# Performance work log

Hardware: AMD Instinct MI355X
Metric: run time of the kernel (lower is better)

The kernel has to match this reference:

```python
import jax, jax.numpy as jnp
from jax import lax

D_MODEL = 4096
BATCH = 1
SEQ = 8192
DEPTH = 2
DEC_BATCH = 8
DEC_SEQ = 64
PAST_LEN = 4096

CHUNK = 64
WINDOW = 128
WIN_CHUNKS = WINDOW // CHUNK
ATTN_WIDTH = D_MODEL // 2
POOL_WIDTH = D_MODEL - ATTN_WIDTH
HEAD_DIM = 64
N_HEADS = ATTN_WIDTH // HEAD_DIM
N_KV_HEADS = N_HEADS // 8
GROUP = N_HEADS // N_KV_HEADS
KV_WIDTH = N_KV_HEADS * HEAD_DIM
POOL_WINDOWS = (2, 4, 8, 16)
N_POOL_GROUPS = len(POOL_WINDOWS)
POOL_GROUP_WIDTH = POOL_WIDTH // N_POOL_GROUPS
POOL_STATE = max(POOL_WINDOWS) - 1
IN_WIDTH = ATTN_WIDTH + 2 * KV_WIDTH + POOL_WIDTH
N_MEM = 256
MEM_HEADS = 4
MEM_HEAD_DIM = 128
MEM_WIDTH = MEM_HEADS * MEM_HEAD_DIM
D_FF = -(-8 * D_MODEL // (3 * 256)) * 256
EPS = 1e-6
NEG_INF = -1e30


def rms_norm(x, g):
    xf = x.astype(jnp.float32)
    y = xf * lax.rsqrt(jnp.mean(xf * xf, axis=-1, keepdims=True) + EPS)
    return (y * g.astype(jnp.float32)).astype(x.dtype)


def alibi_slopes():
    return 2.0 ** (-8.0 * jnp.arange(1, N_HEADS + 1, dtype=jnp.float32) / N_HEADS)


def chunk_band_mask(q_pos, k_pos):
    qc = q_pos[:, :, None] // CHUNK
    kc = k_pos[:, None, :] // CHUNK
    return (k_pos[:, None, :] >= 0) & (kc <= qc) & (kc >= qc - WIN_CHUNKS)


def sink_attention(q, k, v, q_pos, k_pos, sinks):
    f32 = jnp.float32
    s = jnp.einsum('bnqhgd,bnkhd->bnhgqk', q.astype(f32), k.astype(f32)) * (HEAD_DIM ** -0.5)
    dist = jnp.abs(q_pos[:, :, None] - k_pos[:, None, :]).astype(f32)
    slopes = alibi_slopes().reshape(N_KV_HEADS, GROUP, 1, 1)
    s = s - slopes * dist[None, :, None, None]
    s = jnp.where(chunk_band_mask(q_pos, k_pos)[None, :, None, None], s, NEG_INF)
    sink = sinks.astype(f32).reshape(N_KV_HEADS, GROUP, 1, 1)
    m = jnp.maximum(jnp.max(s, axis=-1, keepdims=True), sink)
    p = jnp.exp(s - m)
    denom = jnp.sum(p, axis=-1, keepdims=True) + jnp.exp(sink - m)
    o = jnp.einsum('bnhgqk,bnkhd->bnqhgd', p / denom, v.astype(f32))
    return o.astype(q.dtype)


def band_blocks(k):
    B, T = k.shape[:2]
    nC = T // CHUNK
    kp = jnp.pad(k, ((0, 0), (WINDOW, 0), (0, 0), (0, 0)))
    kp = kp.reshape(B, nC + WIN_CHUNKS, CHUNK, N_KV_HEADS, HEAD_DIM)
    return jnp.concatenate([kp[:, j:j + nC] for j in range(WIN_CHUNKS + 1)], axis=2)


def split_mixer_input(h, w_in, q_gain, k_gain):
    B, T, _ = h.shape
    z = h @ w_in
    q = rms_norm(z[..., :ATTN_WIDTH].reshape(B, T, N_KV_HEADS, GROUP, HEAD_DIM), q_gain)
    k = rms_norm(z[..., ATTN_WIDTH:ATTN_WIDTH + KV_WIDTH].reshape(B, T, N_KV_HEADS, HEAD_DIM), k_gain)
    v = z[..., ATTN_WIDTH + KV_WIDTH:ATTN_WIDTH + 2 * KV_WIDTH].reshape(B, T, N_KV_HEADS, HEAD_DIM)
    u = z[..., ATTN_WIDTH + 2 * KV_WIDTH:]
    return q, k, v, u


def swa_prompt(q, k, v, sinks):
    B, T = q.shape[:2]
    nC = T // CHUNK
    q_pos = jnp.arange(T, dtype=jnp.int32).reshape(nC, CHUNK)
    k_pos = (jnp.arange(nC, dtype=jnp.int32)[:, None] * CHUNK - WINDOW
             + jnp.arange(WINDOW + CHUNK, dtype=jnp.int32)[None, :])
    o = sink_attention(q.reshape(B, nC, CHUNK, N_KV_HEADS, GROUP, HEAD_DIM),
                       band_blocks(k), band_blocks(v), q_pos, k_pos, sinks)
    return o.reshape(B, T, ATTN_WIDTH), k[:, -WINDOW:], v[:, -WINDOW:]


def swa_sample(q, k, v, ck, cv, sinks):
    B, T = q.shape[:2]
    kf = jnp.concatenate([ck.astype(k.dtype), k], axis=1)
    vf = jnp.concatenate([cv.astype(v.dtype), v], axis=1)
    q_pos = (PAST_LEN + jnp.arange(T, dtype=jnp.int32))[None]
    k_pos = (PAST_LEN - WINDOW + jnp.arange(WINDOW + T, dtype=jnp.int32))[None]
    o = sink_attention(q[:, None], kf[:, None], vf[:, None], q_pos, k_pos, sinks)
    return o.reshape(B, T, ATTN_WIDTH), kf[:, -WINDOW:], vf[:, -WINDOW:]


def multi_scale_pool(ext, pos, w_pool, pool_scale):
    B = ext.shape[0]
    T = pos.shape[0]
    xf = ext.astype(jnp.float32)
    cs = jnp.concatenate([jnp.zeros_like(xf[:, :1]), jnp.cumsum(xf, axis=1)], axis=1)
    end = cs[:, POOL_STATE + 1:]
    cur = xf[:, POOL_STATE:]
    outs = []
    for g, w in enumerate(POOL_WINDOWS):
        sl = slice(g * POOL_GROUP_WIDTH, (g + 1) * POOL_GROUP_WIDTH)
        win_sum = end[..., sl] - cs[:, POOL_STATE + 1 - w:POOL_STATE + 1 - w + T, sl]
        cnt = jnp.minimum(pos + 1, w).astype(jnp.float32)[None, :, None]
        outs.append(win_sum / cnt - cur[..., sl])
    d = jnp.stack(outs, axis=2)
    y = jnp.einsum('btgc,gcd->btgd', d, w_pool.astype(jnp.float32)).reshape(B, T, POOL_WIDTH)
    return (y * pool_scale.astype(jnp.float32)).astype(ext.dtype)


def memory_kv(mem, g_mem, w_k, w_v, k_gain):
    B = mem.shape[0]
    hm = rms_norm(mem, g_mem)
    k = rms_norm((hm @ w_k).reshape(B, N_MEM, MEM_HEADS, MEM_HEAD_DIM), k_gain)
    v = (hm @ w_v).reshape(B, N_MEM, MEM_HEADS, MEM_HEAD_DIM)
    return k, v


def cross_attention(h, mk, mv, w_q, q_gain, w_o):
    B, T, _ = h.shape
    q = rms_norm((h @ w_q).reshape(B, T, MEM_HEADS, MEM_HEAD_DIM), q_gain)
    s = jnp.einsum('bthd,bmhd->bhtm', q.astype(jnp.float32), mk.astype(jnp.float32)) * (MEM_HEAD_DIM ** -0.5)
    p = jax.nn.softmax(s, axis=-1)
    o = jnp.einsum('bhtm,bmhd->bthd', p, mv.astype(jnp.float32)).reshape(B, T, MEM_WIDTH)
    return o.astype(h.dtype) @ w_o


def swiglu(h, w_gate, w_up, w_down):
    return (jax.nn.silu(h @ w_gate) * (h @ w_up)) @ w_down


def setup_inputs(seed: int = 0) -> dict:
    key = jax.random.key(seed)
    ks = jax.random.split(key, 32)

    def nrm(k, shape, scale=1.0):
        return jax.random.normal(k, shape, dtype=jnp.float32) * scale

    def gain(k, shape):
        return 1.0 + 0.02 * jax.random.normal(k, shape, dtype=jnp.float32)

    return {
        "x_prompt": nrm(ks[0], (BATCH, SEQ, D_MODEL)),
        "x_sample": nrm(ks[1], (DEC_BATCH, DEC_SEQ, D_MODEL)),
        "cache_attn_k": nrm(ks[2], (DEPTH, DEC_BATCH, WINDOW, N_KV_HEADS, HEAD_DIM)),
        "cache_attn_v": nrm(ks[3], (DEPTH, DEC_BATCH, WINDOW, N_KV_HEADS, HEAD_DIM)),
        "state_pool": nrm(ks[4], (DEPTH, DEC_BATCH, POOL_STATE, POOL_WIDTH)),
        "cache_mem_k": nrm(ks[5], (DEPTH, DEC_BATCH, N_MEM, MEM_HEADS, MEM_HEAD_DIM)),
        "cache_mem_v": nrm(ks[6], (DEPTH, DEC_BATCH, N_MEM, MEM_HEADS, MEM_HEAD_DIM)),
        "mem_prompt": nrm(ks[7], (BATCH, N_MEM, D_MODEL)),
        "g_mix": gain(ks[8], (DEPTH, D_MODEL)),
        "w_in": nrm(ks[9], (DEPTH, D_MODEL, IN_WIDTH), D_MODEL ** -0.5),
        "q_norm": gain(ks[10], (DEPTH, HEAD_DIM)),
        "k_norm": gain(ks[11], (DEPTH, HEAD_DIM)),
        "attn_sinks": nrm(ks[12], (DEPTH, N_HEADS), 0.5),
        "w_pool": nrm(ks[13], (DEPTH, N_POOL_GROUPS, POOL_GROUP_WIDTH, POOL_GROUP_WIDTH), POOL_GROUP_WIDTH ** -0.5),
        "pool_scale": gain(ks[14], (DEPTH, POOL_WIDTH)),
        "w_out": nrm(ks[15], (DEPTH, D_MODEL, D_MODEL), D_MODEL ** -0.5),
        "g_cross": gain(ks[16], (DEPTH, D_MODEL)),
        "g_mem": gain(ks[17], (DEPTH, D_MODEL)),
        "w_q_mem": nrm(ks[18], (DEPTH, D_MODEL, MEM_WIDTH), D_MODEL ** -0.5),
        "w_k_mem": nrm(ks[19], (DEPTH, D_MODEL, MEM_WIDTH), D_MODEL ** -0.5),
        "w_v_mem": nrm(ks[20], (DEPTH, D_MODEL, MEM_WIDTH), D_MODEL ** -0.5),
        "q_norm_mem": gain(ks[21], (DEPTH, MEM_HEAD_DIM)),
        "k_norm_mem": gain(ks[22], (DEPTH, MEM_HEAD_DIM)),
        "w_o_mem": nrm(ks[23], (DEPTH, MEM_WIDTH, D_MODEL), MEM_WIDTH ** -0.5),
        "g_ffn": gain(ks[24], (DEPTH, D_MODEL)),
        "w_gate": nrm(ks[25], (DEPTH, D_MODEL, D_FF), D_MODEL ** -0.5),
        "w_up": nrm(ks[26], (DEPTH, D_MODEL, D_FF), D_MODEL ** -0.5),
        "w_down": nrm(ks[27], (DEPTH, D_FF, D_MODEL), D_FF ** -0.5),
    }


def reference(x_prompt, x_sample, cache_attn_k, cache_attn_v, state_pool, cache_mem_k, cache_mem_v, mem_prompt,
              g_mix, w_in, q_norm, k_norm, attn_sinks, w_pool, pool_scale, w_out,
              g_cross, g_mem, w_q_mem, w_k_mem, w_v_mem, q_norm_mem, k_norm_mem, w_o_mem,
              g_ffn, w_gate, w_up, w_down):
    T_p = x_prompt.shape[1]
    T_s = x_sample.shape[1]
    pos_p = jnp.arange(T_p, dtype=jnp.int32)
    pos_s = PAST_LEN + jnp.arange(T_s, dtype=jnp.int32)
    xp, xs = x_prompt, x_sample
    ak_p, av_p, pl_p, mk_p, mv_p = [], [], [], [], []
    ak_s, av_s, pl_s = [], [], []
    for l in range(DEPTH):
        q, k, v, u = split_mixer_input(rms_norm(xp, g_mix[l]), w_in[l], q_norm[l], k_norm[l])
        a, nk, nv = swa_prompt(q, k, v, attn_sinks[l])
        ext = jnp.pad(u, ((0, 0), (POOL_STATE, 0), (0, 0)))
        pmix = multi_scale_pool(ext, pos_p, w_pool[l], pool_scale[l])
        xp = xp + jnp.concatenate([a, pmix], axis=-1) @ w_out[l]
        ak_p.append(nk); av_p.append(nv); pl_p.append(u[:, -POOL_STATE:])
        q, k, v, u = split_mixer_input(rms_norm(xs, g_mix[l]), w_in[l], q_norm[l], k_norm[l])
        a, nk, nv = swa_sample(q, k, v, cache_attn_k[l], cache_attn_v[l], attn_sinks[l])
        ext = jnp.concatenate([state_pool[l].astype(u.dtype), u], axis=1)
        pmix = multi_scale_pool(ext, pos_s, w_pool[l], pool_scale[l])
        xs = xs + jnp.concatenate([a, pmix], axis=-1) @ w_out[l]
        ak_s.append(nk); av_s.append(nv); pl_s.append(ext[:, -POOL_STATE:])
        mk, mv = memory_kv(mem_prompt, g_mem[l], w_k_mem[l], w_v_mem[l], k_norm_mem[l])
        mk_p.append(mk); mv_p.append(mv)
        xp = xp + cross_attention(rms_norm(xp, g_cross[l]), mk, mv, w_q_mem[l], q_norm_mem[l], w_o_mem[l])
        xs = xs + cross_attention(rms_norm(xs, g_cross[l]), cache_mem_k[l], cache_mem_v[l],
                                  w_q_mem[l], q_norm_mem[l], w_o_mem[l])
        xp = xp + swiglu(rms_norm(xp, g_ffn[l]), w_gate[l], w_up[l], w_down[l])
        xs = xs + swiglu(rms_norm(xs, g_ffn[l]), w_gate[l], w_up[l], w_down[l])
    return (xp, xs,
            jnp.stack(ak_p), jnp.stack(av_p), jnp.stack(pl_p), jnp.stack(mk_p), jnp.stack(mv_p),
            jnp.stack(ak_s), jnp.stack(av_s), jnp.stack(pl_s))
```

## Files before the change

kernel.hip:

```cpp
#include <hip/hip_runtime.h>
#include <cstdio>
#include <cstdint>

#ifndef MK_SPLIT
#define MK_SPLIT 0
#endif

#ifndef PHASE_MASK
#define PHASE_MASK 0x3fff
#endif
#define PH_ON(k) (((PHASE_MASK) >> (k)) & 1)
#ifndef PROBE_DUP
#define PROBE_DUP -1
#endif
#define REP(k) for (int rep_ = 0; rep_ < ((PROBE_DUP == (k)) ? 2 : 1); ++rep_)
#define GAS __attribute__((address_space(1)))
#define LAS __attribute__((address_space(3)))
typedef unsigned short bf16_t;
typedef short bf16x8 __attribute__((ext_vector_type(8)));
typedef short s16x4 __attribute__((ext_vector_type(4)));
typedef float f32x4 __attribute__((ext_vector_type(4)));
typedef float f32x2 __attribute__((ext_vector_type(2)));
typedef unsigned u32x4 __attribute__((ext_vector_type(4)));
typedef unsigned u32x2 __attribute__((ext_vector_type(2)));
// ... 37 lines not shown
constexpr size_t WS_CV = WS_CK + 1 * MiB;
constexpr size_t WS_SLAB = WS_CV + 1 * MiB;
constexpr size_t WS_END = WS_SLAB + 64 * MiB;
constexpr size_t WS_DUMX = WS_END, WS_DUMXB = WS_DUMX + 136 * MiB, WS_DUMSS = WS_DUMXB + 68 * MiB;
constexpr int CW_BAR = 4096;
constexpr int CW_SP = 8192;
static_assert((CW_BAR + 3456) * 4 <= (int)WS_SS && WS_SS + 7 * 8704 * 4 + 256 * 4 <= CTL_ZERO_BYTES, "control region map");

constexpr int RING_BYTES = 131072, MISC_OFF = RING_BYTES + 8192, LDS_BYTES = 147456;

#define RLX_AGENT __ATOMIC_RELAXED, __HIP_MEMORY_SCOPE_AGENT
#define LDS_WAIT() asm volatile("s_waitcnt lgkmcnt(0)" ::: "memory")
#define VM_WAIT() asm volatile("s_waitcnt vmcnt(0)" ::: "memory")
__device__ __forceinline__ unsigned cvt_pk_bf16(float lo, float hi) { unsigned r; asm volatile("v_cvt_pk_bf16_f32 %0, %1, %2" : "=v"(r) : "v"(lo), "v"(hi)); return r; }
__device__ __forceinline__ float wave_sum(float v) {
#pragma unroll
    for (int o = 1; o < 64; o <<= 1) v += __shfl_xor(v, o);
    return v;
}
__device__ __forceinline__ float ex2(float x) { return __builtin_amdgcn_exp2f(x); }
__device__ __forceinline__ float rsq(float x) { return __builtin_amdgcn_rsqf(x); }

#define XB_TMO      128
#define XB_XCNT(j)  (256  + 64 * (j))
#define XB_XSUB(j)  (1280 + 64 * (j))
#define XB_XGEN(j)  (2304 + 64 * (j))
#define XB_TOP      3328
#define XB_TOPGEN   3392
#define XCD_BAR_WORDS 3456
#define XB_SPIN_CAP (1u << 20)
__device__ __forceinline__ unsigned xb_ld(unsigned* p)              { return __hip_atomic_load(p, __ATOMIC_RELAXED, __HIP_MEMORY_SCOPE_AGENT); }
__device__ __forceinline__ unsigned xb_add(unsigned* p, unsigned v) { return __hip_atomic_fetch_add(p, v, __ATOMIC_RELAXED, __HIP_MEMORY_SCOPE_AGENT); }
__device__ __forceinline__ unsigned xb_xcc_id() { return (unsigned)__builtin_amdgcn_s_getreg((3 << 11) | 20) & 0xFu; }
#define XB_SPIN(cond, bar) do { unsigned _sp = 0; while (cond) { __builtin_amdgcn_s_sleep(1); \
    if ((++_sp & 255u) == 0u) { if (xb_ld(&(bar)[XB_TMO])) break; if (_sp > XB_SPIN_CAP) { atomicAdd(&(bar)[XB_TMO], 1u); break; } } } } while (0)
struct XcdBarrier { unsigned* bar; unsigned x; volatile LAS unsigned* st; };
__device__ __forceinline__ XcdBarrier xcd_barrier_post(unsigned* bar, volatile LAS unsigned* st) {
    XcdBarrier b; b.bar = bar; b.x = xb_xcc_id(); b.st = st;
    if (threadIdx.x == 0) (void)xb_add(&bar[XB_XCNT(b.x)], 1u);
    return b;
}
__device__ __forceinline__ void xcd_barrier_complete(unsigned* bar, unsigned x, unsigned& nloc, unsigned& nx) {
    const unsigned G = gridDim.x * gridDim.y * gridDim.z;
    unsigned sum, cnt, mine, sp = 0u;
    for (;;) {
        sum = 0u; cnt = 0u; mine = 0u;
#pragma unroll
        for (unsigned j = 0; j < 16; ++j) { const unsigned c = xb_ld(&bar[XB_XCNT(j)]); sum += c; cnt += (c > 0u) ? 1u : 0u; mine = (j == x) ? c : mine; }
        if (sum == G) break;
        __builtin_amdgcn_s_sleep(1);
        if ((++sp & 255u) == 0u) { if (xb_ld(&bar[XB_TMO])) break; if (sp > XB_SPIN_CAP) { atomicAdd(&bar[XB_TMO], 1u); break; } }
    }
    nloc = mine > 0u ? mine : 1u; nx = cnt > 0u ? cnt : 1u;
}
__device__ __forceinline__ void xcd_barrier(const XcdBarrier& b) {
    asm volatile("s_waitcnt vmcnt(0)" ::: "memory");
    __syncthreads();
    if (threadIdx.x == 0) {
        unsigned* bar = b.bar;
        __builtin_amdgcn_s_waitcnt(0);
        unsigned nloc = b.st[0], nx = b.st[1];
        if (nloc == 0u) { xcd_barrier_complete(bar, b.x, nloc, nx); b.st[0] = nloc; b.st[1] = nx; }
        const unsigned old = xb_add(&bar[XB_XSUB(b.x)], 1u);
        const unsigned gen = old / nloc;
        if (old + 1u == (gen + 1u) * nloc) {
            __builtin_amdgcn_fence(__ATOMIC_RELEASE, "agent");
            asm volatile("s_waitcnt vmcnt(0)" ::: "memory");
            const unsigned og = xb_add(&bar[XB_TOP], 1u);
            const unsigned tg = og / nx;
            if (og + 1u == (tg + 1u) * nx) xb_add(&bar[XB_TOPGEN], 1u);
            else XB_SPIN(xb_ld(&bar[XB_TOPGEN]) == tg, bar);
            __builtin_amdgcn_fence(__ATOMIC_ACQUIRE, "agent");
            xb_add(&bar[XB_XGEN(b.x)], 1u);
            asm volatile("s_waitcnt vmcnt(0)" ::: "memory");
        } else {
            XB_SPIN(xb_ld(&bar[XB_XGEN(b.x)]) == gen, bar);
            __builtin_amdgcn_fence(__ATOMIC_ACQUIRE, "agent");
            asm volatile("s_waitcnt vmcnt(0)" ::: "memory");
        }
    }
    __syncthreads();
}

#define SP_WORDS 1088
#define SP_TOP   1024
__device__ __forceinline__ void sp_arrive(const XcdBarrier& b, unsigned* c) {
    asm volatile("s_waitcnt vmcnt(0)" ::: "memory");
    __syncthreads();
    if (threadIdx.x == 0) {
        __builtin_amdgcn_s_waitcnt(0);
        const unsigned nloc = b.st[0];
        const unsigned old = xb_add(&c[64 * b.x], 1u);
        if (old + 1u == nloc) {
            __builtin_amdgcn_fence(__ATOMIC_RELEASE, "agent");
            asm volatile("s_waitcnt vmcnt(0)" ::: "memory");
            xb_add(&c[SP_TOP], 1u);
        }
    }
}

__device__ __forceinline__ void sp_wait(const XcdBarrier& b, unsigned* c) {
    if (threadIdx.x == 0) { const unsigned nx = b.st[1]; XB_SPIN(xb_ld(&c[SP_TOP]) < nx, b.bar); __builtin_amdgcn_fence(__ATOMIC_ACQUIRE, "agent"); asm volatile("s_waitcnt vmcnt(0)" ::: "memory"); }
    __syncthreads();
}

namespace pg {
constexpr int BM = 256, BK = 64, HALF = 128, HTB = HALF * BK * 2, STAGE_BYTES = 8 * HTB, NXCD = 8, WGM = 8;
constexpr int SLAB_B = 131072;
__host__ __device__ __forceinline__ int lds_byte(int r, int c) { const int st = (r >> 4) * 2 + (c >> 5), rr = r & 15, cc = c & 31, ob = rr * 64 + cc * 2; return st * 1024 + (ob ^ (((ob >> 9) & 1) << 5)); }
__host__ __device__ __forceinline__ void stage_rc(int b, int& R, int& C) { const int st = b / 1024, sb = b % 1024, swz = sb ^ (((sb >> 9) & 1) << 5); R = (st >> 1) * 16 + swz / 64; C = (st & 1) * 32 + (swz % 64) / 2; }
__host__ __device__ __forceinline__ int perm32(int rho) { const int n = rho >> 4, i = rho & 15; return 8 * (i >> 2) + 4 * n + (i & 3); }

struct Unit { int pm, pn, kind, sp, uid; };
__device__ __forceinline__ int remap(int L, int nwg) { const int q = nwg / NXCD, r = nwg % NXCD, xcd = L % NXCD, off = L / NXCD; return (xcd < r ? xcd * (q + 1) : r * (q + 1) + (xcd - r) * q) + off; }
__device__ __forceinline__ void tile_from_wgid(int wgid, int nM, int nN, int& pm, int& pn) {
    const int nig = WGM * nN, gid = wgid / nig, fm = gid * WGM, gsz = (nM - fm) < WGM ? (nM - fm) : WGM;
    pm = fm + ((wgid % nig) % gsz); pn = (wgid % nig) / gsz;
}

struct DescPlain {
    static constexpr bool SPLIT = false, HANDOFF = false; static constexpr int S = 1;
    const bf16_t* A; const bf16_t* B; int lda, ldb, nN, ntile;
    __device__ __forceinline__ int total() const { return NPAN * nN; }
    __device__ __forceinline__ void decode(int L, Unit& u) const { tile_from_wgid(remap(L, NPAN * nN), NPAN, nN, u.pm, u.pn); u.kind = 0; u.sp = -1; u.uid = 0; }
    __device__ __forceinline__ const char* a_ptr(const Unit& u) const { return (const char*)(A + (size_t)u.pm * 256 * lda); }
    __device__ __forceinline__ const char* b_ptr(const Unit& u) const { return (const char*)(B + (size_t)u.pn * 256 * ldb); }
    __device__ __forceinline__ int nt(const Unit&) const { return ntile; }
};
template <int LDA, int LDB, int NN, int NT, int PFULL, int S_>
struct DescTail {
    static constexpr bool SPLIT = true, HANDOFF = true; static constexpr int S = S_, lda = LDA, ldb = LDB, NLEFT = (NPAN - PFULL) * NN;
    const bf16_t* A; const bf16_t* B; const bf16_t* Am; const bf16_t* Bm; int nmem; unsigned char* slab;
    unsigned* wtop = nullptr; unsigned wnx = 0;
    __device__ __forceinline__ bool need_wait(const Unit& u) const { return wtop != nullptr && u.sp >= 0; }
    __device__ __forceinline__ void unit_of(int uid, Unit& u) const { u.sp = -1; u.uid = uid; u.pm = PFULL + uid / NN; u.pn = uid % NN; u.kind = 0; }
    __device__ __forceinline__ int nfull() const { return PFULL * NN + nmem; }
    __device__ __forceinline__ int total() const { return PFULL * NN + nmem + NLEFT * S; }
    __device__ __forceinline__ void decode(int L, Unit& u) const { const int nf = nfull();
        if (L < nf) { const int w = remap(L, nf); u.sp = -1; u.uid = 0;
            if (w < PFULL * NN) { tile_from_wgid(w, PFULL, NN, u.pm, u.pn); u.kind = 0; } else { u.pm = 0; u.pn = w - PFULL * NN; u.kind = 1; } }
        else { const int j = L - nf; u.sp = j % S; u.uid = j / S; u.pm = PFULL + u.uid / NN; u.pn = u.uid % NN; u.kind = 0; } }
    __device__ __forceinline__ static int kt0(int s) { constexpr int e = NT / 2, b = e / S, r = e % S; return s < 0 ? 0 : 2 * (s * b + (s < r ? s : r)); }
    __device__ __forceinline__ int nt(const Unit& u) const { constexpr int e = NT / 2, b = e / S, r = e % S; return u.sp < 0 ? NT : 2 * (b + (u.sp < r ? 1 : 0)); }
    __device__ __forceinline__ const char* a_ptr(const Unit& u) const { return u.kind ? (const char*)Am : (const char*)(A + (size_t)u.pm * 256 * LDA + kt0(u.sp) * 64); }
    __device__ __forceinline__ const char* b_ptr(const Unit& u) const { return (const char*)((u.kind ? Bm : B) + (size_t)u.pn * 256 * LDB + kt0(u.sp) * 64); }
};
struct DescGU {
    static constexpr bool SPLIT = true, HANDOFF = false; static constexpr int S = 2, lda = 4096, ldb = 4096, NLEFT = 108, NFULL = 2816, NN = 86;
    const bf16_t* A; const bf16_t* B; unsigned char* slab;
    __device__ __forceinline__ void unit_of(int uid, Unit& u) const { u.sp = -1; u.uid = uid; u.pm = 32 + (uid & 1); u.pn = 32 + (uid >> 1); u.kind = 0; }
    __device__ __forceinline__ int total() const { return NFULL + NLEFT * S; }
    __device__ __forceinline__ void decode(int L, Unit& u) const {
        if (L < NFULL) { tile_from_wgid(remap(L, NFULL), NPAN, NN, u.pm, u.pn); u.kind = 0; u.sp = -1; u.uid = 0; }
        else { const int j = L - NFULL; unit_of(j >> 1, u); u.sp = j & 1; } }
    __device__ __forceinline__ int nt(const Unit& u) const { return u.sp < 0 ? 64 : 32; }
    __device__ __forceinline__ const char* a_ptr(const Unit& u) const { return (const char*)(A + (size_t)u.pm * 256 * 4096 + (u.sp > 0 ? 2048 : 0)); }
    __device__ __forceinline__ const char* b_ptr(const Unit& u) const { return (const char*)(B + (size_t)u.pn * 256 * 4096 + (u.sp > 0 ? 2048 : 0)); }
};
struct DescFold {
    static constexpr bool SPLIT = false, HANDOFF = false; static constexpr int S = 1;
    const bf16_t* A; const bf16_t* B; int lda, ldb;
    __device__ __forceinline__ int total() const { return 256; }
    __device__ __forceinline__ void decode(int L, Unit& u) const { u.kind = L >> 5; u.pm = (L >> 1) & 15; u.pn = L & 1; u.sp = -1; u.uid = 0; }
    __device__ __forceinline__ const char* a_ptr(const Unit& u) const { return (const char*)(A + (size_t)(u.kind >> 2) * DM * 2048 + (size_t)u.pm * 256 * 2048 + (u.kind & 3) * 512); }
    __device__ __forceinline__ const char* b_ptr(const Unit& u) const { return (const char*)B + (size_t)(u.kind >> 2) * WL_SIZE + ((size_t)(u.kind & 3) * 512 * 512 + (size_t)u.pn * 256 * 512) * 2; }
    __device__ __forceinline__ int nt(const Unit&) const { return 8; }
};
struct DescSplitK {
    static constexpr bool SPLIT = false, HANDOFF = false; static constexpr int S = 1;
    const bf16_t* A; const bf16_t* B; int lda, ldb;
    __device__ __forceinline__ int total() const { return NPAN * 6; }
    __device__ __forceinline__ void decode(int L, Unit& u) const { tile_from_wgid(remap(L, NPAN * 6), NPAN, 6, u.pm, u.pn); u.kind = 0; u.sp = -1; u.uid = 0; }
    __device__ __forceinline__ const char* a_ptr(const Unit& u) const { return (const char*)(A + (size_t)u.pm * 256 * 4096 + (u.pn >> 1) * 1408); }
    __device__ __forceinline__ const char* b_ptr(const Unit& u) const { return (const char*)(B + (size_t)(u.pn & 1) * 256 * 4096 + (u.pn >> 1) * 1408); }
    __device__ __forceinline__ int nt(const Unit& u) const { return (u.pn >> 1) < 2 ? 22 : 20; }
};


struct EpiInProj {
    static constexpr bool PERM = true;
    const float* __restrict__ ss; const float* __restrict__ ssm; const float* __restrict__ qg; const float* __restrict__ kg;
    bf16_t *Q, *K, *V, *U; float* memraw;
    float *akp, *avp, *plp, *aks, *avs, *pls;
    struct Pre { float ssv; };
    __device__ __forceinline__ Pre pre_load(const Unit& u, int ai, int m, int wr, int wc, int fr, int fq) const { const int rl = ai * HALF + wr * 64 + m * 16 + fr; Pre p; p.ssv = (u.kind == 1) ? ssm[rl] : ss[u.pm * BM + rl]; return p; }
    __device__ __forceinline__ void rowgroup(const f32x4 (&a)[2][2], const Pre& pre, const Unit& u, int ai, int m, int wr, int wc, int fr, int fq) const {
        const int rl = ai * HALF + wr * 64 + m * 16 + fr;
        if (u.kind == 1) {
            float* dst = memraw + (size_t)(u.pn >> 2) * 256 * 1024 + (size_t)rl * 1024 + (u.pn & 3) * 256 + wc * 64 + 8 * fq;
            const float rs = rsq(pre.ssv * (1.0f / 4096.0f) + EPS);
#pragma unroll
            for (int bj = 0; bj < 2; ++bj)
#pragma unroll
                for (int n = 0; n < 2; ++n) *(f32x4*)(dst + 32 * bj + 4 * n) = a[bj][n] * rs;
            return;
        }
        const int pn = u.pn;
        const bool normed = pn < 9;
        bf16_t* dst; int ld, cb; float* fo_p = nullptr; float* fo_s = nullptr; int fo_kind = 0;
        if (pn < 8) { dst = Q; ld = 2048; cb = pn * 256; }
        else if (pn == 8) { dst = K; ld = 256; cb = 0; fo_p = akp; fo_s = aks; fo_kind = 1; }
        else if (pn == 9) { dst = V; ld = 256; cb = 0; fo_p = avp; fo_s = avs; fo_kind = 1; }
        else { dst = U; ld = 2048; cb = (pn - 10) * 256; fo_p = plp; fo_s = pls; fo_kind = 2; }
        const int colw = cb + wc * 64 + 8 * fq;
        const bool fout = (fo_kind != 0) && (u.pm >= 31);
        const int row = u.pm * BM + rl;
        const float rs = rsq(pre.ssv * (1.0f / 4096.0f) + EPS);
        f32x4 v[2][2];
#pragma unroll
        for (int bj = 0; bj < 2; ++bj)
#pragma unroll
            for (int n = 0; n < 2; ++n) v[bj][n] = a[bj][n] * rs;
        if (normed) {
            const float* gp = (pn < 8) ? qg : kg;
            float s = 0.f;
#pragma unroll
            for (int bj = 0; bj < 2; ++bj)
#pragma unroll
                for (int n = 0; n < 2; ++n) { const f32x4 x = v[bj][n]; s += (x[0] * x[0] + x[1] * x[1]) + (x[2] * x[2] + x[3] * x[3]); }
            s += __shfl_xor(s, 16); s += __shfl_xor(s, 32);
            float hs = rsq(s * (1.0f / 64.0f) + EPS); if (pn < 8) hs *= QSCALE;
#pragma unroll
            for (int bj = 0; bj < 2; ++bj)
#pragma unroll
                for (int n = 0; n < 2; ++n) v[bj][n] = v[bj][n] * hs * *(const f32x4*)(gp + 32 * bj + 8 * fq + 4 * n);
        }
        bf16_t* rowp = dst + (size_t)row * ld + colw;
#pragma unroll
        for (int bj = 0; bj < 2; ++bj) { u32x4 w; w.x = cvt_pk_bf16(v[bj][0][0], v[bj][0][1]); w.y = cvt_pk_bf16(v[bj][0][2], v[bj][0][3]); w.z = cvt_pk_bf16(v[bj][1][0], v[bj][1][1]); w.w = cvt_pk_bf16(v[bj][1][2], v[bj][1][3]);
            *(u32x4*)(rowp + 32 * bj) = w; }
        if (fout) {
            float* fp = nullptr;
// ... 44 lines not shown
            const f32x4 x0 = (f32x4){__uint_as_float(xo.x << 16), __uint_as_float(xo.x & 0xffff0000u), __uint_as_float(xo.y << 16), __uint_as_float(xo.y & 0xffff0000u)} + a[bj][0];
            const f32x4 x1 = (f32x4){__uint_as_float(xo.z << 16), __uint_as_float(xo.z & 0xffff0000u), __uint_as_float(xo.w << 16), __uint_as_float(xo.w & 0xffff0000u)} + a[bj][1];
            if (yout) { *(f32x4*)(yout + orow + bj * HALF) = x0; *(f32x4*)(yout + orow + bj * HALF + 4) = x1; }
            else { u32x4 w; w.x = cvt_pk_bf16(x0[0], x0[1]); w.y = cvt_pk_bf16(x0[2], x0[3]); w.z = cvt_pk_bf16(x1[0], x1[1]); w.w = cvt_pk_bf16(x1[2], x1[3]); *(u32x4*)(xb + orow + bj * HALF) = w;
#pragma unroll
                for (int e = 0; e < 4; ++e) { const float lo = __uint_as_float(w[e] << 16), hi = __uint_as_float(w[e] & 0xffff0000u); s += lo * lo + hi * hi; } } }
        if (!yout) { s += __shfl_xor(s, 16); s += __shfl_xor(s, 32); if (fq == 0) atomicAdd(ss_out + u.pm * BM + rl, s); }
    }
};

struct EpiF32Part {
    static constexpr bool IDEMP = true; static constexpr bool PERM = true;
    bf16_t* C;
    struct Pre {}; __device__ __forceinline__ Pre pre_load(const Unit&, int, int, int, int, int, int) const { return Pre{}; }
    __device__ __forceinline__ void rowgroup(const f32x4 (&a)[2][2], const Pre& pre, const Unit& u, int ai, int m, int wr, int wc, int fr, int fq) const {
        bf16_t* rowp = C + (size_t)(u.pn >> 1) * M * 512 + (u.pn & 1) * BM + wc * 32 + 8 * fq + (size_t)(u.pm * BM + ai * HALF + wr * 64 + m * 16 + fr) * 512;
#pragma unroll
        for (int bj = 0; bj < 2; ++bj) { u32x4 w; w.x = cvt_pk_bf16(a[bj][0][0], a[bj][0][1]); w.y = cvt_pk_bf16(a[bj][0][2], a[bj][0][3]); w.z = cvt_pk_bf16(a[bj][1][0], a[bj][1][1]); w.w = cvt_pk_bf16(a[bj][1][2], a[bj][1][3]);
            *(u32x4*)(rowp + bj * HALF) = w; }
    }
};

struct EpiSwiGLU {
    static constexpr bool PERM = true;
    const float* __restrict__ ss; bf16_t* H;
    struct Pre { float ssv; };
    __device__ __forceinline__ Pre pre_load(const Unit& u, int ai, int m, int wr, int wc, int fr, int fq) const { Pre p; p.ssv = ss[u.pm * BM + ai * HALF + wr * 64 + m * 16 + fr]; return p; }
    __device__ __forceinline__ void rowgroup(const f32x4 (&a)[2][2], const Pre& pre, const Unit& u, int ai, int m, int wr, int wc, int fr, int fq) const {
        const int row = u.pm * BM + ai * HALF + wr * 64 + m * 16 + fr;
        const float rs = rsq(pre.ssv * (1.0f / 4096.0f) + EPS);
        float h[8];
#pragma unroll
        for (int n = 0; n < 2; ++n)
#pragma unroll
            for (int i = 0; i < 4; ++i) { const float g = a[0][n][i] * rs, uu = a[1][n][i] * rs;
                h[n * 4 + i] = g * uu * __builtin_amdgcn_rcpf(1.0f + ex2(-g * LOG2E)); }
        u32x4 w; w.x = cvt_pk_bf16(h[0], h[1]); w.y = cvt_pk_bf16(h[2], h[3]); w.z = cvt_pk_bf16(h[4], h[5]); w.w = cvt_pk_bf16(h[6], h[7]);
        *(u32x4*)(H + (size_t)row * DFF + u.pn * 128 + wc * 32 + 8 * fq) = w;
    }
};

template <class Desc, class Epi, bool ALIGN_EPI>
__device__ __forceinline__ void gemm_phase(LAS unsigned char* lds, const Desc& D, const Epi& E, int G, int c) {
    int tid = threadIdx.x; asm volatile("" : "+v"(tid));
    const int wid = __builtin_amdgcn_readfirstlane(tid >> 6), lane = tid & 63, wr = wid >> 2, wc = wid & 3, fr = lane & 15, fq = lane >> 4;
    unsigned voffA[2], voffB[2];
#pragma unroll
    for (int i = 0; i < 2; ++i) { int R, C; stage_rc(tid * 16 + i * 8192, R, C); const int Rb = Epi::PERM ? ((R & ~31) + perm32(R & 31)) : R;
        voffA[i] = (unsigned)(R * D.lda + C) * 2u; voffB[i] = (unsigned)(Rb * D.ldb + C) * 2u; }
    const size_t kstep = (size_t)(BK * 2);
    const size_t hstepA = (size_t)HALF * D.lda * 2, hstepB = (size_t)HALF * D.ldb * 2;
    const unsigned ldsw = (unsigned)wid * 1024u;
    const int aoff = lds_byte(wr * 64 + fr, fq * 8), boff = lds_byte(wc * 32 + fr, fq * 8);
    const LAS unsigned char* pA = lds + aoff; const LAS unsigned char* pB = lds + 4 * HTB + boff;
    asm volatile("" : "+v"(pA), "+v"(pB));
#define PG8_SA(b, h) (((b) * 2 + (h)) * HTB)
#define PG8_SB(b, h) ((4 + (b) * 2 + (h)) * HTB)
#define PG8_STAGE(bufoff, gbase, voff) do { _Pragma("unroll") for (int _i = 0; _i < 2; ++_i) \
        __builtin_amdgcn_global_load_lds((const unsigned*)((const char*)(gbase) + (voff)[_i]), (LAS unsigned*)(lds + (bufoff) + ldsw + _i * 8192), 16, 0, 0); } while (0)
#define PG8_LDA(dst, b, h) do { _Pragma("unroll") for (int m = 0; m < 4; ++m) _Pragma("unroll") for (int k = 0; k < 2; ++k) dst[m][k] = *(const LAS bf16x8*)(pA + PG8_SA(b, h) + m * 2048 + k * 1024); } while (0)
#define PG8_LDB(dst, b, h) do { _Pragma("unroll") for (int n = 0; n < 2; ++n) _Pragma("unroll") for (int k = 0; k < 2; ++k) dst[n][k] = *(const LAS bf16x8*)(pB + (PG8_SB(b, h) - 4 * HTB) + n * 2048 + k * 1024); } while (0)
#define PG8_MMA(ai, bj, At, Bt) do { __builtin_amdgcn_s_setprio(1); _Pragma("unroll") for (int m = 0; m < 4; ++m) _Pragma("unroll") for (int n = 0; n < 2; ++n) _Pragma("unroll") for (int k = 0; k < 2; ++k) \
        acc[ai][bj][m][n] = __builtin_amdgcn_mfma_f32_16x16x32_bf16(Bt[n][k], At[m][k], acc[ai][bj][m][n], 0, 0, 0); __builtin_amdgcn_s_setprio(0); } while (0)
#define PG8_WAIT_V(n) asm volatile("s_waitcnt vmcnt(" #n ")" ::: "memory")
#define PG8_WAIT_L(n) asm volatile("s_waitcnt lgkmcnt(" #n ")" ::: "memory")
#define PG8_BAR __builtin_amdgcn_s_barrier()
#define PG8_SCHED __builtin_amdgcn_sched_barrier(0)
    const int total = D.total();
    Unit cur, nxt; int ui = 0;
    if (c >= total) return;
    D.decode(c, cur);
    f32x4 acc[2][2][4][2];
#pragma unroll
    for (int a = 0; a < 2; ++a)
#pragma unroll
        for (int b = 0; b < 2; ++b)
#pragma unroll
            for (int m = 0; m < 4; ++m)
#pragma unroll
                for (int n = 0; n < 2; ++n) acc[a][b][m][n] = (f32x4){0.f, 0.f, 0.f, 0.f};
    bf16x8 At[4][2], B0[2][2], B1[2][2];
    const char* cA = D.a_ptr(cur); const char* cB = D.b_ptr(cur);
    int nt = D.nt(cur);
    bool acq = false;
#define PG8_AWAIT(u_) do { if constexpr (Desc::HANDOFF) { if (D.need_wait(u_) && !acq) { acq = true; \
        if (wid == 0) { unsigned sp_ = 0; \
            while ((unsigned)__builtin_amdgcn_readfirstlane((int)__hip_atomic_load(D.wtop, __ATOMIC_RELAXED, __HIP_MEMORY_SCOPE_AGENT)) < D.wnx) { __builtin_amdgcn_s_sleep(2); if (++sp_ > (1u << 22)) break; } \
            __builtin_amdgcn_fence(__ATOMIC_ACQUIRE, "agent"); asm volatile("s_waitcnt vmcnt(0)" ::: "memory"); } \
        asm volatile("" ::: "memory"); PG8_BAR; asm volatile("" ::: "memory"); } } } while (0)
    PG8_AWAIT(cur);
    PG8_STAGE(PG8_SB(0, 0), cB, voffB); PG8_STAGE(PG8_SB(0, 1), cB + hstepB, voffB); PG8_STAGE(PG8_SA(0, 0), cA, voffA); PG8_STAGE(PG8_SA(0, 1), cA + hstepA, voffA);
    if (wr == 1) PG8_BAR;
    PG8_WAIT_V(2); PG8_BAR;
    PG8_STAGE(PG8_SB(1, 0), cB + kstep, voffB); PG8_STAGE(PG8_SA(1, 0), cA + kstep, voffA); PG8_STAGE(PG8_SB(1, 1), cB + hstepB + kstep, voffB);
    PG8_WAIT_V(6); PG8_BAR;
    for (;;) {
        const int Ln = (ui + 1) * G + c; const bool has_next = Ln < total;
        if (has_next) D.decode(Ln, nxt);
        const char* nA = has_next ? D.a_ptr(nxt) : cA; const char* nB = has_next ? D.b_ptr(nxt) : cB;
        for (int t = 0; t < nt; t += 2) {
            const bool last = (t == nt - 2);
            if (last && has_next) PG8_AWAIT(nxt);
            const char* a1 = cA + (size_t)(t + 1) * kstep;
            const char* a2 = last ? nA : cA + (size_t)(t + 2) * kstep; const char* b2 = last ? nB : cB + (size_t)(t + 2) * kstep;
            const char* a3 = a2 + kstep; const char* b3 = b2 + kstep;
            PG8_LDB(B0, 0, 0); PG8_LDB(B1, 0, 1); PG8_SCHED; PG8_LDA(At, 0, 0); PG8_STAGE(PG8_SA(1, 1), a1 + hstepA, voffA);
            PG8_WAIT_V(8); PG8_WAIT_L(0); PG8_BAR; PG8_MMA(0, 0, At, B0); PG8_MMA(0, 1, At, B1); PG8_BAR; PG8_SCHED;
            PG8_LDA(At, 0, 1); PG8_STAGE(PG8_SB(0, 0), b2, voffB); PG8_STAGE(PG8_SB(0, 1), b2 + hstepB, voffB); PG8_STAGE(PG8_SA(0, 0), a2, voffA);
            PG8_WAIT_V(8); PG8_WAIT_L(0); PG8_BAR; PG8_MMA(1, 0, At, B0); PG8_MMA(1, 1, At, B1); PG8_BAR; PG8_SCHED;
            PG8_LDB(B0, 1, 0); PG8_LDB(B1, 1, 1); PG8_SCHED; PG8_LDA(At, 1, 0); PG8_STAGE(PG8_SA(0, 1), a2 + hstepA, voffA);
            PG8_WAIT_V(8); PG8_WAIT_L(0); PG8_BAR; PG8_MMA(0, 0, At, B0); PG8_MMA(0, 1, At, B1); PG8_BAR; PG8_SCHED;
            PG8_LDA(At, 1, 1); PG8_STAGE(PG8_SB(1, 0), b3, voffB); PG8_STAGE(PG8_SB(1, 1), b3 + hstepB, voffB); PG8_STAGE(PG8_SA(1, 0), a3, voffA);
            PG8_WAIT_V(8); PG8_WAIT_L(0); PG8_BAR; PG8_MMA(1, 0, At, B0); PG8_MMA(1, 1, At, B1); PG8_BAR; PG8_SCHED;
        }
        if constexpr (ALIGN_EPI) { if (wr == 0) PG8_BAR; }
        { int fr_ = fr, fq_ = fq, wr_ = wr, wc_ = wc, ln_ = lane; asm volatile("" : "+v"(fr_), "+v"(fq_), "+v"(ln_)); asm volatile("" : "+s"(wr_), "+s"(wc_));
          bool slabbed = false;
          if constexpr (Desc::SPLIT) {
              if (cur.sp >= 0) {
                  const __amdgpu_buffer_rsrc_t rs = __builtin_amdgcn_make_buffer_rsrc((void*)(D.slab + (size_t)(cur.uid * Desc::S + cur.sp) * SLAB_B), (short)0, SLAB_B, 0x00020000);
                  const int loff = ((wr_ * 4 + wc_) * 16 * 64 + ln_) * 16;
#pragma unroll
                  for (int rp = 0; rp < 16; ++rp) { const f32x4 a0 = acc[rp >> 3][(rp >> 2) & 1][rp & 3][0], a1 = acc[rp >> 3][(rp >> 2) & 1][rp & 3][1];
                      u32x4 w; w.x = cvt_pk_bf16(a0[0], a0[1]); w.y = cvt_pk_bf16(a0[2], a0[3]); w.z = cvt_pk_bf16(a1[0], a1[1]); w.w = cvt_pk_bf16(a1[2], a1[3]);
                      __builtin_amdgcn_raw_buffer_store_b128(w, rs, loff, rp * 1024, 0); }
                  slabbed = true;
              }
          }
          if (!slabbed) {
              typename Epi::Pre pre[2][4];
#pragma unroll
              for (int ai = 0; ai < 2; ++ai)
#pragma unroll
                  for (int m = 0; m < 4; ++m) pre[ai][m] = E.pre_load(cur, ai, m, wr_, wc_, fr_, fq_);
#pragma unroll
              for (int ai = 0; ai < 2; ++ai)
#pragma unroll
                  for (int m = 0; m < 4; ++m) { const f32x4 v[2][2] = {{acc[ai][0][m][0], acc[ai][0][m][1]}, {acc[ai][1][m][0], acc[ai][1][m][1]}}; E.rowgroup(v, pre[ai][m], cur, ai, m, wr_, wc_, fr_, fq_); }
          } }
        if (!has_next) break;
#pragma unroll
        for (int a = 0; a < 2; ++a)
#pragma unroll
            for (int b = 0; b < 2; ++b)
#pragma unroll
                for (int m = 0; m < 4; ++m)
#pragma unroll
                    for (int n = 0; n < 2; ++n) acc[a][b][m][n] = (f32x4){0.f, 0.f, 0.f, 0.f};
        cur = nxt; cA = nA; cB = nB; ++ui; nt = D.nt(cur);
        if constexpr (ALIGN_EPI) { if (wr == 1) PG8_BAR; }
    }
    PG8_WAIT_V(0);
    if constexpr (!ALIGN_EPI) { if (wr == 0) PG8_BAR; }
    PG8_BAR;
#undef PG8_SA
#undef PG8_SB
#undef PG8_STAGE
#undef PG8_LDA
#undef PG8_LDB
#undef PG8_MMA
#undef PG8_WAIT_V
#undef PG8_WAIT_L
#undef PG8_BAR
#undef PG8_SCHED
#undef PG8_AWAIT
}
template <class Desc, class Epi>
__device__ __forceinline__ void reduce_pass(const Desc& D, const Epi& E, int vcu, int G, int wave, int lane) {
    constexpr int S = Desc::S, NT = Desc::NLEFT * 64, TB = (S >= 4) ? 1 : 2;
    const int gw = vcu * 8 + wave, NGW = G * 8, fr = lane & 15, fq = lane >> 4;
// ... 394 lines not shown
    __shared__ __attribute__((aligned(16))) unsigned char lds_raw[LDS_BYTES];
    LAS unsigned char* lds = (LAS unsigned char*)lds_raw;
    volatile LAS unsigned* MISC = (volatile LAS unsigned*)(lds + MISC_OFF);
    const int tid = threadIdx.x, lane = tid & 63, wave = __builtin_amdgcn_readfirstlane(tid >> 6);
    const int G = gridDim.x, bx = blockIdx.x; const int vcu = (G % 8 == 0) ? (bx % 8) * (G / 8) + bx / 8 : bx;
    unsigned char* ws = args.ws;
    unsigned* ctl = (unsigned*)(ws + WS_CTL);
    if (tid < 32) MISC[tid] = 0u;
    __syncthreads();
    XcdBarrier bar; bar.bar = ctl + CW_BAR; bar.x = 0; bar.st = nullptr;
#if !MK_SPLIT
    bar = xcd_barrier_post(ctl + CW_BAR, MISC + 8);
#endif
    const int lo = args.ph_lo, hi = args.ph_hi;
#define IN(k) (lo <= (k) && (k) < hi)
#if MK_SPLIT
#define SEAM(k) do { } while (0)
#else
#define SEAM(k) do { if (IN(k) && IN((k) + 1)) xcd_barrier(bar); } while (0)
#endif
#define FRESH_IDS() int tid_ = threadIdx.x; asm volatile("" : "+v"(tid_)); const int lane_ = tid_ & 63, wave_ = __builtin_amdgcn_readfirstlane(tid_ >> 6)
    float* ssb = (float*)(ws + WS_SS);
    bf16_t* XB = (bf16_t*)(ws + WS_XB); bf16_t* QB = (bf16_t*)(ws + WS_Q); bf16_t* KB = (bf16_t*)(ws + WS_K); bf16_t* VB = (bf16_t*)(ws + WS_V);
    bf16_t* UB = (bf16_t*)(ws + WS_U); bf16_t* MIX = (bf16_t*)(ws + WS_MIX); bf16_t* QP = (bf16_t*)(ws + WS_QP);
    bf16_t* OMB = (bf16_t*)(ws + WS_OM); bf16_t* HB = (bf16_t*)(ws + WS_H);

    if (PH_ON(12) && IN(0)) REP(12) { FRESH_IDS(); p0_prologue(args, lds, vcu, G, tid_, wave_, lane_); }
    SEAM(0);

    for (int l = 0; l < DEPTH; ++l) {
        const int pb = 1 + 12 * l;
        unsigned char* wl = ws + WS_W + (size_t)l * WL_SIZE;
        typedef pg::DescTail<4096, 4096, 18, 64, 28, 2> DIn;
        typedef pg::DescTail<4096, 4096, 16, 64, 32, 8> DOut;
        typedef pg::DescTail<DFF, DFF, 16, 172, 32, 8> DDn;
        if ((PH_ON(0) && IN(pb)) || (PH_ON(1) && IN(pb + 1))) {
            DIn D{XB, (const bf16_t*)(wl + WL_IN), (const bf16_t*)(ws + WS_MEMB), (const bf16_t*)(ws + WS_WKV), l == 0 ? 8 : 0, ws + WS_SLAB, l > 0 ? ctl + CW_SP + 2 * SP_WORDS + SP_TOP : nullptr, MISC[9]};
            pg::EpiInProj E{ssb + (3 * l) * SS_STRIDE, (const float*)(ws + WS_SSM), args.in[I_QN] + l * 64, args.in[I_KN] + l * 64, QB, KB, VB, UB, (float*)(ws + WS_MEMRAW),
                            args.out + O_AKP + (size_t)l * 128 * 256, args.out + O_AVP + (size_t)l * 128 * 256, args.out + O_PLP + (size_t)l * 15 * 2048,
                            args.out + O_AKS + (size_t)l * 8 * 128 * 256, args.out + O_AVS + (size_t)l * 8 * 128 * 256, args.out + O_PLS + (size_t)l * 8 * 15 * 2048};
            if (PH_ON(0) && IN(pb)) REP(0) pg::gemm_phase<DIn, pg::EpiInProj, true>(lds, D, E, G, bx);
            SEAM(pb);
            if (PH_ON(1) && IN(pb + 1)) { FRESH_IDS(); pg::reduce_pass<DIn, pg::EpiInProj>(D, E, vcu, G, wave_, lane_); }
        }
        if (l == 0 && PH_ON(13) && IN(pb + 1)) REP(13) {
            pg::DescFold D{(const bf16_t*)(ws + WS_WLOW), (const bf16_t*)(ws + WS_W + WL_P), 2048, 512};
            pg::EpiFold E{ws + WS_W + WL_OUT};
            pg::gemm_phase<pg::DescFold, pg::EpiFold, true>(lds, D, E, G, bx);
        }
        if (IN(pb + 1)) sp_arrive(bar, ctl + CW_SP + (3 + l) * SP_WORDS);
        if (PH_ON(2) && IN(pb + 2)) REP(2) {
            FRESH_IDS();
            const bf16_t* CK = (const bf16_t*)(ws + WS_CK) + (size_t)l * 8 * 128 * 256; const bf16_t* CV = (const bf16_t*)(ws + WS_CV) + (size_t)l * 8 * 128 * 256;
            if (!swa_phase(lds, bx, G, QB, KB, VB, CK, CV, args.in[I_SINK] + l * NHEAD, MIX, tid_, wave_, lane_, bar, ctl + CW_SP + (3 + l) * SP_WORDS)) sp_wait(bar, ctl + CW_SP + (3 + l) * SP_WORDS);
            pool_diff(args, l, vcu, G, tid_);
            if (l == 0) mem_finalize(args, vcu, G, wave_, lane_);
        }
        SEAM(pb + 2);
        if ((PH_ON(3) && IN(pb + 3)) || (PH_ON(4) && IN(pb + 4))) {
            DOut D{MIX, (const bf16_t*)(wl + WL_OUT), nullptr, nullptr, 0, ws + WS_SLAB};
            pg::EpiResid E{XB, ssb + (3 * l + 1) * SS_STRIDE, nullptr};
            if (PH_ON(3) && IN(pb + 3)) { if (PROBE_DUP == 3) { pg::EpiResid Ed{XB, (float*)(ws + WS_DUMSS), (float*)(ws + WS_DUMX)}; pg::gemm_phase<DOut, pg::EpiResid, true>(lds, D, Ed, G, bx); }
                pg::gemm_phase<DOut, pg::EpiResid, true>(lds, D, E, G, bx); }
            SEAM(pb + 3);
            if (PH_ON(4) && IN(pb + 4)) { FRESH_IDS(); pg::reduce_pass<DOut, pg::EpiResid>(D, E, vcu, G, wave_, lane_); }
        }
        SEAM(pb + 4);
        if (PH_ON(5) && IN(pb + 5)) REP(5) {
            pg::DescSplitK D{XB, (const bf16_t*)(wl + WL_Q), 4096, 4096};
            pg::EpiF32Part E{QP};
            pg::gemm_phase<pg::DescSplitK, pg::EpiF32Part, true>(lds, D, E, G, bx);
        }
        SEAM(pb + 5);
        if (PH_ON(6) && IN(pb + 6)) REP(6) {
            FRESH_IDS();
            const float* ssc = ssb + (3 * l + 1) * SS_STRIDE; const float* qg = args.in[I_QNM] + l * 128;
            for (int L = bx; L < 160; L += G) {
                if (L < 128) cross_unit(lds, (L >> 2) * 256, 256, L & 3, (const bf16_t*)(ws + WS_MKB) + (size_t)l * 256 * 512, (const bf16_t*)(ws + WS_MVB) + (size_t)l * 256 * 512, QP, ssc, qg, OMB, tid_, wave_, lane_);
                else { const int b = (L - 128) >> 2; cross_unit(lds, MP + 64 * b, 64, L & 3, (const bf16_t*)(ws + WS_MKS) + ((size_t)l * 8 + b) * 256 * 512, (const bf16_t*)(ws + WS_MVS) + ((size_t)l * 8 + b) * 256 * 512, QP, ssc, qg, OMB, tid_, wave_, lane_); }
            }
        }
        SEAM(pb + 6);
        if (PH_ON(7) && IN(pb + 7)) {
            pg::DescPlain D{OMB, (const bf16_t*)(wl + WL_OM), 512, 512, 16, 8};
            pg::EpiResid E{XB, ssb + (3 * l + 2) * SS_STRIDE, nullptr};
            if (PROBE_DUP == 7) { pg::EpiResid Ed{XB, (float*)(ws + WS_DUMSS), (float*)(ws + WS_DUMX)}; pg::gemm_phase<pg::DescPlain, pg::EpiResid, true>(lds, D, Ed, G, bx); }
            pg::gemm_phase<pg::DescPlain, pg::EpiResid, true>(lds, D, E, G, bx);
        }
        SEAM(pb + 7);
        if ((PH_ON(8) && IN(pb + 8)) || (PH_ON(9) && IN(pb + 9))) {
            pg::DescGU D{XB, (const bf16_t*)(wl + WL_GU), ws + WS_SLAB};
            pg::EpiSwiGLU E{ssb + (3 * l + 2) * SS_STRIDE, HB};
            if (PH_ON(8) && IN(pb + 8)) REP(8) pg::gemm_phase<pg::DescGU, pg::EpiSwiGLU, true>(lds, D, E, G, bx);
            SEAM(pb + 8);
            if (PH_ON(9) && IN(pb + 9)) { FRESH_IDS(); pg::reduce_pass<pg::DescGU, pg::EpiSwiGLU>(D, E, vcu, G, wave_, lane_); }
        }
        if (DEFER_L1 && l == 0 && IN(pb + 9)) { FRESH_IDS(); weights_pass(args, lds + wave_ * 16384, vcu * 8 + wave_, G * 8, lane_, 1); }
        if (IN(pb + 9)) sp_arrive(bar, ctl + CW_SP + l * SP_WORDS);
        if ((PH_ON(10) && IN(pb + 10)) || (PH_ON(11) && IN(pb + 11))) {
            DDn D{HB, (const bf16_t*)(wl + WL_D), nullptr, nullptr, 0, ws + WS_SLAB, ctl + CW_SP + l * SP_WORDS + SP_TOP, MISC[9]};
            pg::EpiResid E{XB, ssb + (3 * l + 3) * SS_STRIDE, l + 1 < DEPTH ? nullptr : args.out};
            if (PH_ON(10) && IN(pb + 10)) { if (PROBE_DUP == 10) { pg::EpiResid Ed{XB, (float*)(ws + WS_DUMSS), (float*)(ws + WS_DUMX)}; pg::gemm_phase<DDn, pg::EpiResid, true>(lds, D, Ed, G, bx); }
                pg::gemm_phase<DDn, pg::EpiResid, true>(lds, D, E, G, bx); }
            SEAM(pb + 10);
            if (PH_ON(11) && IN(pb + 11)) { FRESH_IDS(); pg::reduce_pass<DDn, pg::EpiResid>(D, E, vcu, G, wave_, lane_); }
        }
        if (l + 1 < DEPTH && IN(pb + 11)) sp_arrive(bar, ctl + CW_SP + 2 * SP_WORDS);
    }
#undef IN
#undef SEAM
#undef FRESH_IDS
}

extern "C" void kernel_launch(void* const* d_in, const int* in_sizes, int n_in, void* d_out, int out_size, void* d_ws, size_t ws_size, hipStream_t stream) {
    static int grid = 0;
    if (grid == 0) {
        if (n_in != 28 || out_size != (int)O_END || ws_size < WS_END) { fprintf(stderr, "kernel_launch: unexpected shapes (n_in %d out %d ws %zu)\n", n_in, out_size, ws_size); grid = -1; return; }
        int dev = 0, cus = 0;
        if (hipGetDevice(&dev) != hipSuccess || hipDeviceGetAttribute(&cus, hipDeviceAttributeMultiprocessorCount, dev) != hipSuccess) { grid = -1; return; }
        int per_cu = 0;
        if (hipOccupancyMaxActiveBlocksPerMultiprocessor(&per_cu, (const void*)fwd, 512, 0) != hipSuccess || per_cu < 1) { fprintf(stderr, "kernel_launch: occupancy query says %d\n", per_cu); }
        (void)hipGetLastError();
        grid = cus;
    }
    if (grid < 0) return;
    (void)hipMemsetAsync((char*)d_ws + WS_CTL, 0, CTL_ZERO_BYTES, stream);
    Args a{};
    for (int i = 0; i < 28; ++i) a.in[i] = (const float*)d_in[i];
    a.out = (float*)d_out; a.ws = (unsigned char*)d_ws;
#if MK_SPLIT
    for (int p = 0; p < N_PHASES; ++p) { a.ph_lo = p; a.ph_hi = p + 1; hipLaunchKernelGGL(fwd, dim3(grid), dim3(512), 0, stream, a); }
#else
    a.ph_lo = 0; a.ph_hi = N_PHASES;
    hipLaunchKernelGGL(fwd, dim3(grid), dim3(512), 0, stream, a);
#endif
}
```

Measured before the change: 5.512 ms.

## Replace grid barrier before gate/up GEMM with per-row-block split-phase handoff

Splits the cross-attention output projection into a main part (row panels 0-31) and a tail part (panels 32-33). The tail runs on the last blocks of the grid, and each part signals its own split-phase counter. The full grid barrier between the out-projection and the SwiGLU gate/up GEMM goes away; each gate/up unit instead waits only on the counter that covers its input rows. The spacing of the split-phase counters is halved so the extra counter sets fit in the control region. This lets the FFN start while the out-projection is still finishing, at the cost of more spin-wait handoff logic and a tighter counter layout.

```diff
diff --git a/kernel.hip b/kernel.hip
--- a/kernel.hip
+++ b/kernel.hip
@@ -143,15 +143,15 @@
     __syncthreads();
 }
 
-#define SP_WORDS 1088
-#define SP_TOP   1024
+#define SP_WORDS 576
+#define SP_TOP   512
 __device__ __forceinline__ void sp_arrive(const XcdBarrier& b, unsigned* c) {
     asm volatile("s_waitcnt vmcnt(0)" ::: "memory");
     __syncthreads();
     if (threadIdx.x == 0) {
         __builtin_amdgcn_s_waitcnt(0);
         const unsigned nloc = b.st[0];
-        const unsigned old = xb_add(&c[64 * b.x], 1u);
+        const unsigned old = xb_add(&c[32 * b.x], 1u);
         if (old + 1u == nloc) {
             __builtin_amdgcn_fence(__ATOMIC_RELEASE, "agent");
             asm volatile("s_waitcnt vmcnt(0)" ::: "memory");
@@ -188,12 +188,22 @@
     __device__ __forceinline__ const char* b_ptr(const Unit& u) const { return (const char*)(B + (size_t)u.pn * 256 * ldb); }
     __device__ __forceinline__ int nt(const Unit&) const { return ntile; }
 };
+struct DescOM {
+    static constexpr bool SPLIT = false, HANDOFF = false; static constexpr int S = 1;
+    const bf16_t* A; const bf16_t* B; int part; int lda = 512, ldb = 512;
+    __device__ __forceinline__ int total() const { return part ? 32 : 512; }
+    __device__ __forceinline__ void decode(int L, Unit& u) const { if (part) { u.pm = 32 + (L >> 4); u.pn = L & 15; } else tile_from_wgid(remap(L, 512), 32, 16, u.pm, u.pn); u.kind = 0; u.sp = -1; u.uid = 0; }
+    __device__ __forceinline__ const char* a_ptr(const Unit& u) const { return (const char*)(A + (size_t)u.pm * 256 * 512); }
+    __device__ __forceinline__ const char* b_ptr(const Unit& u) const { return (const char*)(B + (size_t)u.pn * 256 * 512); }
+    __device__ __forceinline__ int nt(const Unit&) const { return 8; }
+};
 template <int LDA, int LDB, int NN, int NT, int PFULL, int S_>
 struct DescTail {
     static constexpr bool SPLIT = true, HANDOFF = true; static constexpr int S = S_, lda = LDA, ldb = LDB, NLEFT = (NPAN - PFULL) * NN;
     const bf16_t* A; const bf16_t* B; const bf16_t* Am; const bf16_t* Bm; int nmem; unsigned char* slab;
     unsigned* wtop = nullptr; unsigned wnx = 0;
-    __device__ __forceinline__ bool need_wait(const Unit& u) const { return wtop != nullptr && u.sp >= 0; }
+    __device__ __forceinline__ int wait_level(const Unit& u) const { return (wtop != nullptr && u.sp >= 0) ? 1 : 0; }
+    __device__ __forceinline__ const unsigned* wait_word(int) const { return wtop; }
     __device__ __forceinline__ void unit_of(int uid, Unit& u) const { u.sp = -1; u.uid = uid; u.pm = PFULL + uid / NN; u.pn = uid % NN; u.kind = 0; }
     __device__ __forceinline__ int nfull() const { return PFULL * NN + nmem; }
     __device__ __forceinline__ int total() const { return PFULL * NN + nmem + NLEFT * S; }
@@ -207,8 +217,11 @@
     __device__ __forceinline__ const char* b_ptr(const Unit& u) const { return (const char*)((u.kind ? Bm : B) + (size_t)u.pn * 256 * LDB + kt0(u.sp) * 64); }
 };
 struct DescGU {
-    static constexpr bool SPLIT = true, HANDOFF = false; static constexpr int S = 2, lda = 4096, ldb = 4096, NLEFT = 108, NFULL = 2816, NN = 86;
+    static constexpr bool SPLIT = true, HANDOFF = true; static constexpr int S = 2, lda = 4096, ldb = 4096, NLEFT = 108, NFULL = 2816, NN = 86;
     const bf16_t* A; const bf16_t* B; unsigned char* slab;
+    unsigned* wA; unsigned* wB; unsigned wnx;
+    __device__ __forceinline__ int wait_level(const Unit& u) const { return u.pm >= 32 ? 2 : 1; }
+    __device__ __forceinline__ const unsigned* wait_word(int lv) const { return lv == 2 ? wB : wA; }
     __device__ __forceinline__ void unit_of(int uid, Unit& u) const { u.sp = -1; u.uid = uid; u.pm = 32 + (uid & 1); u.pn = 32 + (uid >> 1); u.kind = 0; }
     __device__ __forceinline__ int total() const { return NFULL + NLEFT * S; }
     __device__ __forceinline__ void decode(int L, Unit& u) const {
@@ -419,10 +432,10 @@
     bf16x8 At[4][2], B0[2][2], B1[2][2];
     const char* cA = D.a_ptr(cur); const char* cB = D.b_ptr(cur);
     int nt = D.nt(cur);
-    bool acq = false;
-#define PG8_AWAIT(u_) do { if constexpr (Desc::HANDOFF) { if (D.need_wait(u_) && !acq) { acq = true; \
-        if (wid == 0) { unsigned sp_ = 0; \
-            while ((unsigned)__builtin_amdgcn_readfirstlane((int)__hip_atomic_load(D.wtop, __ATOMIC_RELAXED, __HIP_MEMORY_SCOPE_AGENT)) < D.wnx) { __builtin_amdgcn_s_sleep(2); if (++sp_ > (1u << 22)) break; } \
+    int acq = 0;
+#define PG8_AWAIT(u_) do { if constexpr (Desc::HANDOFF) { const int lv_ = D.wait_level(u_); if (lv_ > acq) { acq = lv_; \
+        if (wid == 0) { unsigned sp_ = 0; unsigned* wp_ = const_cast<unsigned*>(D.wait_word(lv_)); \
+            while ((unsigned)__builtin_amdgcn_readfirstlane((int)__hip_atomic_load(wp_, __ATOMIC_RELAXED, __HIP_MEMORY_SCOPE_AGENT)) < D.wnx) { __builtin_amdgcn_s_sleep(2); if (++sp_ > (1u << 22)) break; } \
             __builtin_amdgcn_fence(__ATOMIC_ACQUIRE, "agent"); asm volatile("s_waitcnt vmcnt(0)" ::: "memory"); } \
         asm volatile("" ::: "memory"); PG8_BAR; asm volatile("" ::: "memory"); } } } while (0)
     PG8_AWAIT(cur);
@@ -983,14 +996,15 @@
         }
         SEAM(pb + 6);
         if (PH_ON(7) && IN(pb + 7)) {
-            pg::DescPlain D{OMB, (const bf16_t*)(wl + WL_OM), 512, 512, 16, 8};
             pg::EpiResid E{XB, ssb + (3 * l + 2) * SS_STRIDE, nullptr};
-            if (PROBE_DUP == 7) { pg::EpiResid Ed{XB, (float*)(ws + WS_DUMSS), (float*)(ws + WS_DUMX)}; pg::gemm_phase<pg::DescPlain, pg::EpiResid, true>(lds, D, Ed, G, bx); }
-            pg::gemm_phase<pg::DescPlain, pg::EpiResid, true>(lds, D, E, G, bx);
-        }
-        SEAM(pb + 7);
+            { pg::DescOM D{OMB, (const bf16_t*)(wl + WL_OM), 0}; pg::gemm_phase<pg::DescOM, pg::EpiResid, true>(lds, D, E, G, bx); }
+            sp_arrive(bar, ctl + CW_SP + (5 + 2 * l) * SP_WORDS);
+            { const int omb = G >= 72 ? G - 40 : 0;
+              pg::DescOM D{OMB, (const bf16_t*)(wl + WL_OM), 1}; pg::gemm_phase<pg::DescOM, pg::EpiResid, true>(lds, D, E, G, bx >= omb ? bx - omb : (1 << 20)); }
+            sp_arrive(bar, ctl + CW_SP + (6 + 2 * l) * SP_WORDS);
+        }
         if ((PH_ON(8) && IN(pb + 8)) || (PH_ON(9) && IN(pb + 9))) {
-            pg::DescGU D{XB, (const bf16_t*)(wl + WL_GU), ws + WS_SLAB};
+            pg::DescGU D{XB, (const bf16_t*)(wl + WL_GU), ws + WS_SLAB, ctl + CW_SP + (5 + 2 * l) * SP_WORDS + SP_TOP, ctl + CW_SP + (6 + 2 * l) * SP_WORDS + SP_TOP, MISC[9]};
             pg::EpiSwiGLU E{ssb + (3 * l + 2) * SS_STRIDE, HB};
             if (PH_ON(8) && IN(pb + 8)) REP(8) pg::gemm_phase<pg::DescGU, pg::EpiSwiGLU, true>(lds, D, E, G, bx);
             SEAM(pb + 8);
```

Result: no change. 5.496 ms (-0.3%).
